# Performance work log

Hardware: AMD Instinct MI355X
Metric: run time of the kernel (lower is better)

Reference implementation:

```python
import jax, jax.numpy as jnp
from jax import lax
import numpy as np

D_MODEL = 4096
BATCH = 2
SEQ = 4096
DEPTH = 2

CHUNK = 64
Q_BLOCK = 128
HEAD_DIM = 128
N_MIX_HEADS = D_MODEL // HEAD_DIM
A_HEADS = N_MIX_HEADS // 2
LEFT_CHUNKS = 8
BAND = (LEFT_CHUNKS + 1) * CHUNK
REL_CLIP = 256
B_HEADS = N_MIX_HEADS // 2
MLA_Q_LORA = 1536
MLA_KV_LORA = 512
MLA_NOPE = 128
MLA_ROPE = 64
MLA_V = 128
C_HEADS = N_MIX_HEADS // 2
C_KV_HEADS = 4
IDX_HEADS = 32
IDX_HD = 64
DSA_TOPK_MAX = 256
D_HEADS = N_MIX_HEADS // 2
FOX_FORGET_BIAS = 2.0
MEM_TOKENS = 256
MEM_HEADS = 4
MEM_HD = 128
PEER_HEADS = 8
PEER_DKEY = 256
N_KEYS = 128
N_EXPERTS = N_KEYS * N_KEYS
PEER_TOPK = 16
PEER_BLOCK = 64
ROPE_THETA = 10000.0
LN_EPS = 1e-5
RMS_EPS = 1e-6
DEEPNORM_ALPHA = (2 * DEPTH) ** 0.25
DEEPNORM_BETA = (8 * DEPTH) ** -0.25
N_EVEN = (DEPTH + 1) // 2
N_ODD = DEPTH // 2

A_W = A_HEADS * HEAD_DIM
AB_SPLITS = [A_W, A_W, A_W, MLA_Q_LORA, MLA_KV_LORA, MLA_ROPE]
AB_IN_COLS = sum(AB_SPLITS)
AB_MIX = A_HEADS * HEAD_DIM + B_HEADS * MLA_V
C_QW = C_HEADS * HEAD_DIM
C_KW = C_KV_HEADS * HEAD_DIM
D_W = D_HEADS * HEAD_DIM
CD_SPLITS = [C_QW, C_KW, C_KW, IDX_HEADS * IDX_HD, IDX_HD, IDX_HEADS, D_W, D_W, D_W, D_HEADS]
CD_IN_COLS = sum(CD_SPLITS)
CD_MIX = C_QW + D_W
MEM_W = MEM_HEADS * MEM_HD


def split_cols(h, sizes):
    offs = [int(o) for o in np.cumsum(sizes)[:-1]]
    return jnp.split(h, offs, axis=-1)


def layer_norm(x, g, b):
    xf = x.astype(jnp.float32)
    xc = xf - jnp.mean(xf, -1, keepdims=True)
    var = jnp.mean(xc * xc, -1, keepdims=True)
    return (xc * lax.rsqrt(var + LN_EPS) * g + b).astype(x.dtype)


def rms_norm(x, g):
    xf = x.astype(jnp.float32)
    return (xf * lax.rsqrt(jnp.mean(xf * xf, -1, keepdims=True) + RMS_EPS) * g).astype(x.dtype)


def rope(x):
    S, dim = x.shape[1], x.shape[-1]
    half = dim // 2
    inv = ROPE_THETA ** (-jnp.arange(half, dtype=jnp.float32) * 2.0 / dim)
    ang = jnp.arange(S, dtype=jnp.float32)[:, None] * inv[None, :]
    cos = jnp.cos(ang)[None, :, None, :]
    sin = jnp.sin(ang)[None, :, None, :]
    xf = x.astype(jnp.float32)
    x1, x2 = xf[..., :half], xf[..., half:]
    return jnp.concatenate([x1 * cos - x2 * sin, x2 * cos + x1 * sin], -1).astype(x.dtype)


def swept_attention(q, k, v, frame_causal, log_decay_cum=None):
    B, S, H, dk = q.shape
    scale = dk ** -0.5
    kpos = jnp.arange(S)
    ct = None if log_decay_cum is None else jnp.swapaxes(log_decay_cum, 1, 2)

    def block(i):
        start = i * Q_BLOCK
        qb = lax.dynamic_slice_in_dim(q, start, Q_BLOCK, axis=1)
        qpos = start + jnp.arange(Q_BLOCK)
        s = jnp.einsum('bqhd,bkhd->bhqk', qb, k, preferred_element_type=jnp.float32) * scale
        if frame_causal:
            mask = kpos[None, :] <= qpos[:, None]
        else:
            mask = (kpos[None, :] // CHUNK) <= (qpos[:, None] // CHUNK)
        if ct is not None:
            cq = lax.dynamic_slice_in_dim(ct, start, Q_BLOCK, axis=2)
            s = s + cq[..., :, None] - ct[:, :, None, :]
        p = jax.nn.softmax(jnp.where(mask, s, -jnp.inf), axis=-1)
        return jnp.einsum('bhqk,bkhd->bqhd', p.astype(v.dtype), v)

    out = lax.map(block, jnp.arange(S // Q_BLOCK))
    return jnp.swapaxes(out, 0, 1).reshape(B, S, H, v.shape[-1])


def chunk_band_attention(q, k, v, rel_bias):
    B, S, H, d = q.shape
    pad = LEFT_CHUNKS * CHUNK
    kp = jnp.pad(k, ((0, 0), (pad, 0), (0, 0), (0, 0)))
    vp = jnp.pad(v, ((0, 0), (pad, 0), (0, 0), (0, 0)))
    rel = jnp.arange(CHUNK)[:, None] + pad - jnp.arange(BAND)[None, :]
    bias = rel_bias[:, jnp.clip(rel, -REL_CLIP, REL_CLIP) + REL_CLIP].astype(jnp.float32)
    scale = d ** -0.5

    def block(c):
        qb = lax.dynamic_slice_in_dim(q, c * CHUNK, CHUNK, axis=1)
        kb = lax.dynamic_slice_in_dim(kp, c * CHUNK, BAND, axis=1)
        vb = lax.dynamic_slice_in_dim(vp, c * CHUNK, BAND, axis=1)
        s = jnp.einsum('bqhd,bkhd->bhqk', qb, kb, preferred_element_type=jnp.float32) * scale + bias
        valid = (c * CHUNK - pad + jnp.arange(BAND)) >= 0
        p = jax.nn.softmax(jnp.where(valid, s, -jnp.inf), axis=-1)
        return jnp.einsum('bhqk,bkhd->bqhd', p.astype(vb.dtype), vb)

    out = lax.map(block, jnp.arange(S // CHUNK))
    return jnp.swapaxes(out, 0, 1).reshape(B, S, H, d)


def dsa_attention(q, k, v, qi, ki, wi):
    B, S, H, d = q.shape
    G = k.shape[2]
    R = H // G
    topk = min(DSA_TOPK_MAX, S // 4)
    scale = d ** -0.5
    kchunk = jnp.arange(S) // CHUNK
    wi = wi.astype(jnp.float32) * IDX_HEADS ** -0.5
    gather = jax.vmap(lambda t, ii: t[ii])

    def block(i):
        start = i * Q_BLOCK
        qb = lax.dynamic_slice_in_dim(q, start, Q_BLOCK, axis=1)
        qib = lax.dynamic_slice_in_dim(qi, start, Q_BLOCK, axis=1)
        wib = lax.dynamic_slice_in_dim(wi, start, Q_BLOCK, axis=1)
        qchunk = (start + jnp.arange(Q_BLOCK)) // CHUNK
        idx_logit = jnp.einsum('bqhd,bkd->bqhk', qib, ki, preferred_element_type=jnp.float32) * IDX_HD ** -0.5
        score = jnp.einsum('bqh,bqhk->bqk', wib, jax.nn.relu(idx_logit))
        admissible = kchunk[None, :] <= qchunk[:, None]
        _, sel = lax.top_k(jnp.where(admissible, score, -jnp.inf), topk)
        sel_ok = kchunk[sel] <= qchunk[None, :, None]
        k_sel = gather(k, sel)
        v_sel = gather(v, sel)
        s = jnp.einsum('bqgrd,bqkgd->bqgrk', qb.reshape(B, Q_BLOCK, G, R, d), k_sel,
                       preferred_element_type=jnp.float32) * scale
        p = jax.nn.softmax(jnp.where(sel_ok[:, :, None, None, :], s, -jnp.inf), axis=-1)
        o = jnp.einsum('bqgrk,bqkgd->bqgrd', p.astype(v.dtype), v_sel)
        return o.reshape(B, Q_BLOCK, H, d)

    out = lax.map(block, jnp.arange(S // Q_BLOCK))
    return jnp.swapaxes(out, 0, 1).reshape(B, S, H, d)


def mixer_ab(x, w_in, rel_bias, q_norm, w_uq, kv_norm, w_ukv, w_out):
    B, S, _ = x.shape
    qa, ka, va, cq, ckv, kr = split_cols(x @ w_in, AB_SPLITS)
    oa = chunk_band_attention(qa.reshape(B, S, A_HEADS, HEAD_DIM), ka.reshape(B, S, A_HEADS, HEAD_DIM),
                              va.reshape(B, S, A_HEADS, HEAD_DIM), rel_bias)
    qb = (rms_norm(cq, q_norm) @ w_uq).reshape(B, S, B_HEADS, MLA_NOPE + MLA_ROPE)
    qb = jnp.concatenate([qb[..., :MLA_NOPE], rope(qb[..., MLA_NOPE:])], -1)
    kv = (rms_norm(ckv, kv_norm) @ w_ukv).reshape(B, S, B_HEADS, MLA_NOPE + MLA_V)
    k_rope = jnp.broadcast_to(rope(kr[:, :, None, :]), (B, S, B_HEADS, MLA_ROPE))
    kb = jnp.concatenate([kv[..., :MLA_NOPE], k_rope], -1)
    ob = swept_attention(qb, kb, kv[..., MLA_NOPE:], frame_causal=False)
    o = jnp.concatenate([oa.reshape(B, S, -1), ob.reshape(B, S, -1)], -1)
    return o @ w_out


def mixer_cd(x, w_in, forget_bias, w_out):
    B, S, _ = x.shape
    qc, kc, vc, qi, ki, wi, qd, kd, vd, fd = split_cols(x @ w_in, CD_SPLITS)
    oc = dsa_attention(rope(qc.reshape(B, S, C_HEADS, HEAD_DIM)),
                       rope(kc.reshape(B, S, C_KV_HEADS, HEAD_DIM)),
                       vc.reshape(B, S, C_KV_HEADS, HEAD_DIM),
                       rope(qi.reshape(B, S, IDX_HEADS, IDX_HD)),
                       rope(ki[:, :, None, :])[:, :, 0, :],
                       wi)
    log_f = jax.nn.log_sigmoid(fd.astype(jnp.float32) + forget_bias.astype(jnp.float32))
    cum = lax.cumsum(log_f, axis=1)
    od = swept_attention(qd.reshape(B, S, D_HEADS, HEAD_DIM), kd.reshape(B, S, D_HEADS, HEAD_DIM),
                         vd.reshape(B, S, D_HEADS, HEAD_DIM), frame_causal=True, log_decay_cum=cum)
    o = jnp.concatenate([oc.reshape(B, S, -1), od.reshape(B, S, -1)], -1)
    return o @ w_out


def memory_cross_attention(x, mem, w_q, w_kv, w_o):
    B, S, _ = x.shape
    M = mem.shape[1]
    q = (x @ w_q).reshape(B, S, MEM_HEADS, MEM_HD)
    kv = (mem @ w_kv).reshape(B, M, 2, MEM_HEADS, MEM_HD)
    s = jnp.einsum('bshd,bmhd->bhsm', q, kv[:, :, 0], preferred_element_type=jnp.float32) * MEM_HD ** -0.5
    p = jax.nn.softmax(s, axis=-1)
    o = jnp.einsum('bhsm,bmhd->bshd', p.astype(kv.dtype), kv[:, :, 1])
    return o.reshape(B, S, MEM_W) @ w_o


def peer_ffn(x, w_q, sub_keys, u_tab, v_tab):
    B, S, D = x.shape
    q = (x @ w_q).reshape(B, S, PEER_HEADS, 2, PEER_DKEY // 2)
    s = jnp.einsum('bshpd,hpnd->bshpn', q, sub_keys, preferred_element_type=jnp.float32)
    top_s, top_i = lax.top_k(s, PEER_TOPK)
    cand_s = (top_s[..., 0, :, None] + top_s[..., 1, None, :]).reshape(B, S, PEER_HEADS, PEER_TOPK * PEER_TOPK)
    cand_i = (top_i[..., 0, :, None] * N_KEYS + top_i[..., 1, None, :]).reshape(B, S, PEER_HEADS, PEER_TOPK * PEER_TOPK)
    best_s, best_j = lax.top_k(cand_s, PEER_TOPK)
    idx = jnp.take_along_axis(cand_i, best_j, axis=-1)
    gate = jax.nn.softmax(best_s, axis=-1)
    nb = (B * S) // PEER_BLOCK
    hk = PEER_HEADS * PEER_TOPK
    xs = (x.reshape(nb, PEER_BLOCK, D), idx.reshape(nb, PEER_BLOCK, hk), gate.reshape(nb, PEER_BLOCK, hk))

    def block(args):
        xb, ib, gb = args
        act = jax.nn.gelu(jnp.einsum('tkd,td->tk', u_tab[ib], xb, preferred_element_type=jnp.float32),
                          approximate=False)
        return jnp.einsum('tk,tkd->td', (gb * act).astype(v_tab.dtype), v_tab[ib])

    return lax.map(block, xs).reshape(B, S, D)


def setup_inputs(seed: int = 0) -> dict:
    key = jax.random.key(seed)
    ks = iter(jax.random.split(key, 24))

    def nrm(shape, scale):
        return jax.random.normal(next(ks), shape, jnp.float32) * scale

    L = DEPTH
    return {
        'x': nrm((BATCH, SEQ, D_MODEL), 1.0),
        'mem': nrm((BATCH, MEM_TOKENS, D_MODEL), 1.0),
        'ab_w_in': nrm((N_EVEN, D_MODEL, AB_IN_COLS), D_MODEL ** -0.5),
        'a_rel_bias': nrm((N_EVEN, A_HEADS, 2 * REL_CLIP + 1), 0.5),
        'b_q_norm': 1.0 + nrm((N_EVEN, MLA_Q_LORA), 0.02),
        'b_w_uq': nrm((N_EVEN, MLA_Q_LORA, B_HEADS * (MLA_NOPE + MLA_ROPE)), MLA_Q_LORA ** -0.5),
# ... rest of the reference not shown
```

## Files before the change

kernel.hip:

```cpp
#include <hip/hip_runtime.h>
#include <cstdio>
#include <cstdint>

#define GAS __attribute__((address_space(1)))
#define LAS __attribute__((address_space(3)))
typedef unsigned short bf16_t;
typedef short bf16x8 __attribute__((ext_vector_type(8)));
typedef float f32x4 __attribute__((ext_vector_type(4)));
typedef float f32x16 __attribute__((ext_vector_type(16)));
typedef unsigned u32x4 __attribute__((ext_vector_type(4)));
typedef unsigned u32x2 __attribute__((ext_vector_type(2)));
typedef float f32x2 __attribute__((ext_vector_type(2)));

#ifndef PROBE_DUP
#define PROBE_DUP -1
#endif
#ifndef PROBE_EXTRA_PHASE
#define PROBE_EXTRA_PHASE -1
#endif
#ifndef MK_PER_PHASE
#define MK_PER_PHASE 0
#endif

constexpr int NB = 2, SEQ = 4096, T = NB * SEQ, DM = 4096;
// ... 513 lines not shown
        const unsigned* mrow = (const unsigned*)(ws + WS_MASK) + (size_t)t * 128;
        float m = NEG, l = 0.f, o0 = 0.f, o1 = 0.f;
        for (int s0 = s_lo; s0 < s_hi; s0 += 64) {
            const int s = s0 + w.lane; bool valid = s < s_hi;
            if (MODE == 2) { if (valid) valid = (mrow[s >> 5] >> (s & 31)) & 1u; }
            float x = NEG;
            if (valid) {
                const bf16_t* kp = kbase + (size_t)s * ldk; float acc = 0.f;
#pragma unroll 4
                for (int d0 = 0; d0 < 128; d0 += 8) { const bf16x8 kv = *(const bf16x8*)(kp + d0);
#pragma unroll
                    for (int e = 0; e < 8; ++e) acc += qs[d0 + e] * bf2f((bf16_t)kv[e]); }
                if (MODE == 1) { const bf16_t* kr = (const bf16_t*)(ws + WS_KR) + ((size_t)b * SEQ + s) * 64;
#pragma unroll 4
                    for (int d0 = 0; d0 < 64; d0 += 8) { const bf16x8 kv = *(const bf16x8*)(kr + d0);
#pragma unroll
                        for (int e = 0; e < 8; ++e) acc += qs[128 + d0 + e] * bf2f((bf16_t)kv[e]); } }
                x = acc * scale;
                if (MODE == 0) { int rel = sp - s; rel = rel < -256 ? -256 : (rel > 256 ? 256 : rel); x += relb[rel + 256]; }
                if (MODE == 3) x += ct - cum[s];
            }
            const float mx = wave_max(x);
            if (mx == NEG) continue;
            const float mn = fmaxf(m, mx); const float p = valid ? __expf(x - mn) : 0.f; const float al = __expf(m - mn);
            l = l * al + wave_sum(p); o0 *= al; o1 *= al; m = mn;
            for (int j = 0; j < 64; ++j) { const float pj = __shfl(p, j);
                if (pj != 0.f) { const bf16_t* vp = vbase + (size_t)(s0 + j) * ldv; o0 += pj * bf2f(vp[w.lane]); o1 += pj * bf2f(vp[w.lane + 64]); } }
        }
        const float rl = 1.f / l;
        op[w.lane] = (bf16_t)f2bf(o0 * rl); op[w.lane + 64] = (bf16_t)f2bf(o1 * rl);
    }
}

namespace fa {
constexpr int SHM_V = 64 * 128 * 2;
constexpr int LDS_V = 0, LDS_K = 2 * SHM_V, LDS_WS = LDS_K + 2 * 64 * 384, LDS_RELB = LDS_WS + 8 * 64 * 4, LDS_CS = LDS_RELB + 2304, LDS_END = LDS_CS + 512;
#define FA_KSWZ(row, colB, RS) ((row) * (RS) + ((colB) ^ (((row) & 7) << 4)))
__device__ __forceinline__ int v_st(int k, int c) { const int kk = (k & ~0xC) | ((k & 4) << 1) | ((k & 8) >> 1); return ((kk >> 3) * 4 + (c >> 5)) * 512 + ((kk & 7) * 32 + (c & 31)) * 2; }
__device__ __forceinline__ int v_rd_base(int lane) { return ((lane & 3) << 3) | (((lane >> 2) & 3) << 6) | (((lane >> 4) & 1) << 5) | (((lane >> 5) & 1) << 8); }
__device__ __forceinline__ unsigned cvtpk(float lo, float hi) { unsigned r; asm volatile("v_cvt_pk_bf16_f32 %0, %1, %2" : "=v"(r) : "v"(lo), "v"(hi)); return r; }
typedef short s16x4 __attribute__((ext_vector_type(4)));

template <int DK>
__device__ __forceinline__ void qkt(f32x16& p0, f32x16& p1, LAS const char* Kb, int r32, int hi, const bf16x8* qr) {
    constexpr int RS = DK * 2;
    p0 = f32x16{}; p1 = f32x16{};
    LAS const char* kb[4];
#pragma unroll
    for (int dd = 0; dd < 4; ++dd) kb[dd] = Kb + FA_KSWZ(r32, (dd * 16 + hi * 8) * 2, RS);
#pragma unroll
    for (int d0 = 0; d0 < DK / 16; ++d0) { LAS const char* ap = kb[d0 & 3] + (d0 >> 2) * 128;
        const bf16x8 b0 = *(LAS const bf16x8*)ap;
        const bf16x8 b1 = *(LAS const bf16x8*)(ap + 32 * RS);
        p0 = __builtin_amdgcn_mfma_f32_32x32x16_bf16(b0, qr[d0], p0, 0, 0, 0);
        p1 = __builtin_amdgcn_mfma_f32_32x32x16_bf16(b1, qr[d0], p1, 0, 0, 0); }
}
__device__ __forceinline__ void pv_tile(f32x16* o, int vb0, bf16x8 pa0, bf16x8 pa1, bf16x8 pa2, bf16x8 pa3) {
#define FA_TRRD(dst, off) asm volatile("ds_read_b64_tr_b16 %0, %1 offset:%2" : "=&v"(dst) : "v"(vb0), "i"(off) : "memory")
#define FA_PV_D0(d0) do { s16x4 l0, l1, l2, l3, h0, h1, h2, h3; constexpr int b_ = (d0) * 512; \
        FA_TRRD(l0, b_); FA_TRRD(h0, b_ + 2048); FA_TRRD(l1, b_ + 4096); FA_TRRD(h1, b_ + 6144); FA_TRRD(l2, b_ + 8192); FA_TRRD(h2, b_ + 10240); FA_TRRD(l3, b_ + 12288); FA_TRRD(h3, b_ + 14336); \
        asm volatile("s_waitcnt lgkmcnt(0)" ::: "memory"); __builtin_amdgcn_sched_barrier(0); \
        o[d0] = __builtin_amdgcn_mfma_f32_32x32x16_bf16(pa0, (bf16x8){l0[0], l0[1], l0[2], l0[3], h0[0], h0[1], h0[2], h0[3]}, o[d0], 0, 0, 0); \
        o[d0] = __builtin_amdgcn_mfma_f32_32x32x16_bf16(pa1, (bf16x8){l1[0], l1[1], l1[2], l1[3], h1[0], h1[1], h1[2], h1[3]}, o[d0], 0, 0, 0); \
        o[d0] = __builtin_amdgcn_mfma_f32_32x32x16_bf16(pa2, (bf16x8){l2[0], l2[1], l2[2], l2[3], h2[0], h2[1], h2[2], h2[3]}, o[d0], 0, 0, 0); \
        o[d0] = __builtin_amdgcn_mfma_f32_32x32x16_bf16(pa3, (bf16x8){l3[0], l3[1], l3[2], l3[3], h3[0], h3[1], h3[2], h3[3]}, o[d0], 0, 0, 0); } while (0)
    FA_PV_D0(0); FA_PV_D0(1); FA_PV_D0(2); FA_PV_D0(3);
// ... 14 lines not shown
    float ps = 0.f;
#pragma unroll
    for (int r = 0; r < 16; ++r) ps += p0[r];
#pragma unroll
    for (int r = 0; r < 16; ++r) ps += p1[r];
    { auto rr = __builtin_amdgcn_permlane32_swap(__float_as_uint(ps), __float_as_uint(ps), false, false);
      ps = __uint_as_float(rr[0]) + __uint_as_float(rr[1]); }
    l_reg = l_reg * alpha + ps;
#define FA_PK4(P, B_, OUT) do { unsigned a0 = cvtpk(P[B_+0], P[B_+1]), a1 = cvtpk(P[B_+2], P[B_+3]); \
        unsigned b0 = cvtpk(P[B_+4], P[B_+5]), b1 = cvtpk(P[B_+6], P[B_+7]); \
        auto r0 = __builtin_amdgcn_permlane32_swap(a0, b0, false, false); auto r1 = __builtin_amdgcn_permlane32_swap(a1, b1, false, false); \
        u32x4 wv = {r0[0], r1[0], r0[1], r1[1]}; OUT = *reinterpret_cast<bf16x8*>(&wv); } while (0)
    FA_PK4(p0, 0, pa0); FA_PK4(p0, 8, pa1); FA_PK4(p1, 0, pa2); FA_PK4(p1, 8, pa3);
#undef FA_PK4
}

template <int MODE>
__device__ __forceinline__ void attn_unit(const Args& a, int layer, LAS unsigned char* lds, int b, int h, int qb) {
    constexpr int DK = (MODE == 1) ? 192 : 128, RS = DK * 2, SHM_K = 64 * RS, NQ = DK / 16;
    constexpr float C2 = (MODE == 1) ? 1.4426950408889634f * 0.07216878364870322f : 1.4426950408889634f * 0.08838834764831845f;
    constexpr float L2E = 1.4426950408889634f;
    unsigned char* ws = a.ws;
    const int tid = threadIdx.x, wid = __builtin_amdgcn_readfirstlane(tid >> 6), lane = tid & 63, r32 = lane & 31, hi = lane >> 5;
    const int P0 = qb * 256, qlo = P0 + wid * 32, row = qlo + r32, cw = qlo >> 6;
    const size_t tb = (size_t)b * SEQ;
    const float NEG = -__builtin_inff();
    const bf16_t* Kg; const bf16_t* Vg; int ldk, ldv; bf16_t* Og; int ldo; int j_lo = 0, j_hi;
    if (MODE == 0) { const bf16_t* P = (const bf16_t*)(ws + WS_PROJ); Kg = P + tb * AB_MAIN + 2048 + h * 128; Vg = Kg + 2048; ldk = ldv = AB_MAIN; Og = (bf16_t*)(ws + WS_ATT) + (tb + qlo) * DM + h * 128; ldo = DM;
        j_lo = (P0 >> 6) - 8; if (j_lo < 0) j_lo = 0; j_hi = (P0 >> 6) + 4; }
    else if (MODE == 1) { Kg = (const bf16_t*)(ws + WS_KVB) + tb * 4096 + h * 256; Vg = Kg + 128; ldk = ldv = 4096; Og = (bf16_t*)(ws + WS_ATT) + (tb + qlo) * DM + 2048 + h * 128; ldo = DM; j_hi = (P0 >> 6) + 4; }
    else if (MODE == 2) { const bf16_t* P = (const bf16_t*)(ws + WS_PROJ); Kg = P + tb * CD_MAIN + 2048 + (h >> 2) * 128; Vg = Kg + 512; ldk = ldv = CD_MAIN; Og = (bf16_t*)(ws + WS_ATT) + (tb + qlo) * DM + h * 128; ldo = DM; j_hi = (P0 >> 6) + 4; }
    else if (MODE == 3) { const bf16_t* P = (const bf16_t*)(ws + WS_PROJ); Kg = P + tb * CD_MAIN + 7168 + h * 128; Vg = Kg + 2048; ldk = ldv = CD_MAIN; Og = (bf16_t*)(ws + WS_ATT) + (tb + qlo) * DM + 2048 + h * 128; ldo = DM; j_hi = (P0 >> 6) + 4; }
    else { Kg = (const bf16_t*)(ws + WS_KVM) + ((size_t)layer * 512 + b * 256) * 1024 + h * 128; Vg = Kg + 512; ldk = ldv = 1024; Og = (bf16_t*)(ws + WS_MEMO) + (tb + qlo) * 512 + h * 128; ldo = 512; j_hi = 4; }
    const int NT = j_hi - j_lo;
    bf16x8 qr[NQ];
    if (MODE == 4) { const float* mq = (const float*)(ws + WS_MQP) + (tb + row) * 512 + h * 128;
#pragma unroll
        for (int d0 = 0; d0 < NQ; ++d0) { const float* p = mq + d0 * 16 + hi * 8; f32x4 s0 = {0.f, 0.f, 0.f, 0.f}, s1 = s0;
#pragma unroll
            for (int z = 0; z < 4; ++z) { s0 += *(const f32x4*)(p + (size_t)z * T * 512); s1 += *(const f32x4*)(p + (size_t)z * T * 512 + 4); }
            u32x4 wv = {cvtpk(s0[0], s0[1]), cvtpk(s0[2], s0[3]), cvtpk(s1[0], s1[1]), cvtpk(s1[2], s1[3])}; qr[d0] = *reinterpret_cast<bf16x8*>(&wv); } }
    else { const bf16_t* Qg;
        if (MODE == 0) Qg = (const bf16_t*)(ws + WS_PROJ) + (tb + row) * AB_MAIN + h * 128;
        else if (MODE == 1) Qg = (const bf16_t*)(ws + WS_QB) + (tb + row) * 3072 + h * 192;
        else if (MODE == 2) Qg = (const bf16_t*)(ws + WS_PROJ) + (tb + row) * CD_MAIN + h * 128;
        else Qg = (const bf16_t*)(ws + WS_PROJ) + (tb + row) * CD_MAIN + 5120 + h * 128;
#pragma unroll
        for (int d0 = 0; d0 < NQ; ++d0) qr[d0] = *(const bf16x8*)(Qg + d0 * 16 + hi * 8); }
    LAS char* V_lds = (LAS char*)lds + LDS_V; LAS char* K_lds = (LAS char*)lds + LDS_K;
    LAS float* wsc = (LAS float*)(lds + LDS_WS) + wid * 64; LAS float* relb = (LAS float*)(lds + LDS_RELB); LAS float* csl = (LAS float*)(lds + LDS_CS);
    const int vbase = (int)(unsigned)(uintptr_t)V_lds + v_rd_base(lane);
    const bf16_t* KRg = (const bf16_t*)(ws + WS_KR) + tb * 64;
    const float* cum = (const float*)(ws + WS_CUM) + ((size_t)b * 16 + h) * SEQ;
    const unsigned* mrow = (const unsigned*)(ws + WS_MASK) + (tb + row) * 128;
    float ctl = 0.f; if (MODE == 3) ctl = cum[row] * L2E;
    if (MODE == 0) { const float* rb = a.in[I_A_REL_BIAS] + h * 513; for (int i = tid; i < 513; i += 512) relb[i] = rb[i] * L2E; }
    float m_reg = -1e30f, l_reg = 0.f; f32x16 o[4] = {};
    unsigned mk0 = 0u, mk1 = 0u; float st_cs = 0.f;
    constexpr int NKI = (DK == 192) ? 3 : 2;
    int koff[NKI]; bool krope[NKI]; int voff[2];
#pragma unroll
    for (int i = 0; i < NKI; ++i) { const int off = (wid * NKI + i) * 1024 + lane * 16; const int rw = off / RS, sw = off - rw * RS, cb = sw ^ ((rw & 7) << 4);
        krope[i] = (DK == 192) && (cb >= 256); koff[i] = krope[i] ? rw * 64 + ((cb - 256) >> 1) : rw * ldk + (cb >> 1); }
#pragma unroll
    for (int i = 0; i < 2; ++i) { const int off = (wid * 2 + i) * 1024 + lane * 16; const int sub = off >> 9, within = off & 511, kk = ((sub >> 2) << 3) | (within >> 6);
        const int k = (kk & ~0xC) | ((kk & 4) << 1) | ((kk & 8) >> 1), c = (sub & 3) * 32 + ((within & 63) >> 1); voff[i] = k * ldv + c; }
#define FA_DMA(j, bf) do { const int k0_ = (j) * 64; \
        _Pragma("unroll") for (int i_ = 0; i_ < NKI; ++i_) { const bf16_t* s_ = (DK == 192 && krope[i_]) ? (KRg + (size_t)k0_ * 64 + koff[i_]) : (Kg + (size_t)k0_ * ldk + koff[i_]); \
            __builtin_amdgcn_global_load_lds((const unsigned*)s_, (LAS unsigned*)(K_lds + (bf) * SHM_K + (wid * NKI + i_) * 1024), 16, 0, 0); } \
        _Pragma("unroll") for (int i_ = 0; i_ < 2; ++i_) \
            __builtin_amdgcn_global_load_lds((const unsigned*)(Vg + (size_t)k0_ * ldv + voff[i_]), (LAS unsigned*)(V_lds + (bf) * SHM_V + (wid * 2 + i_) * 1024), 16, 0, 0); \
        if (MODE == 3) { if (tid < 64) st_cs = cum[k0_ + tid] * L2E; } } while (0)
#define FA_CSW(bf) do { if (MODE == 3) { if (tid < 64) csl[(bf) * 64 + tid] = st_cs; } } while (0)
    __syncthreads();
    FA_DMA(j_lo, 0); asm volatile("s_waitcnt vmcnt(0)" ::: "memory"); FA_CSW(0);
    __syncthreads();
#pragma unroll 1
    for (int t = 0; t < NT; ++t) {
        const int buf = t & 1, j = j_lo + t, kbp = j * 64;
        if (t + 1 < NT) FA_DMA(j + 1, buf ^ 1);
        bool act;
        if (MODE == 0) act = (j >= cw - 8) && (j <= cw);
        else if (MODE == 1 || MODE == 2) act = (j <= cw);
        else if (MODE == 3) act = (kbp <= qlo + 31);
        else act = true;
        if (MODE == 2) { if (act) { const u32x2 mm = *(const u32x2*)(mrow + 2 * j); mk0 = mm.x; mk1 = mm.y; } }
        if (act) {
            f32x16 p0, p1;
            qkt<DK>(p0, p1, K_lds + buf * SHM_K, r32, hi, qr);
            if (MODE == 0) {
                if (qlo - (kbp + 63) >= 256) { const float bf_ = relb[512];
#pragma unroll
                    for (int r = 0; r < 16; ++r) { p0[r] = fmaf(p0[r], C2, bf_); p1[r] = fmaf(p1[r], C2, bf_); } }
                else { const int dq = row - kbp - 4 * hi;
#pragma unroll
                    for (int r = 0; r < 16; ++r) { const int c = (r & 3) + 8 * (r >> 2);
                        int i0 = dq - c; i0 = i0 < -256 ? -256 : (i0 > 256 ? 256 : i0); int i1 = dq - c - 32; i1 = i1 < -256 ? -256 : (i1 > 256 ? 256 : i1);
                        p0[r] = fmaf(p0[r], C2, relb[i0 + 256]); p1[r] = fmaf(p1[r], C2, relb[i1 + 256]);
                        if ((r & 3) == 3) __builtin_amdgcn_sched_barrier(0); } }
            } else if (MODE == 3) {
                LAS const float* cs = csl + buf * 64 + 4 * hi;
#pragma unroll
                for (int q4 = 0; q4 < 4; ++q4) { const f32x4 c0 = *(LAS const f32x4*)(cs + 8 * q4), c1 = *(LAS const f32x4*)(cs + 32 + 8 * q4);
#pragma unroll
                    for (int e = 0; e < 4; ++e) { p0[4 * q4 + e] = fmaf(p0[4 * q4 + e], C2, ctl - c0[e]); p1[4 * q4 + e] = fmaf(p1[4 * q4 + e], C2, ctl - c1[e]); }
                    __builtin_amdgcn_sched_barrier(0); }
                if (kbp + 63 > qlo) { const int dq = row - kbp - 4 * hi;
#pragma unroll
                    for (int r = 0; r < 16; ++r) { const int c = (r & 3) + 8 * (r >> 2); if (dq - c < 0) p0[r] = NEG; if (dq - c - 32 < 0) p1[r] = NEG; } }
            } else {
#pragma unroll
                for (int r = 0; r < 16; ++r) { p0[r] *= C2; p1[r] *= C2; }
                if (MODE == 2) {
#pragma unroll
                    for (int r = 0; r < 16; ++r) { const int c = (r & 3) + 8 * (r >> 2) + 4 * hi; if (!((mk0 >> c) & 1u)) p0[r] = NEG; if (!((mk1 >> c) & 1u)) p1[r] = NEG; } }
            }
            float alpha; bf16x8 pa0, pa1, pa2, pa3;
            softmax_tile(p0, p1, m_reg, l_reg, alpha, pa0, pa1, pa2, pa3);
            if (__any(alpha < 1.f)) { if (hi == 0) wsc[r32] = alpha; LDS_WAIT();
// ... 39 lines not shown
    for (int t = w.gw; t < T; t += w.ngw) {
        const bf16_t* row = P + (size_t)t * AB_MAIN;
        float s = 0.f;
        for (int j = 0; j < 3; ++j) { const bf16x8 v = *(const bf16x8*)(row + 6144 + (j * 64 + w.lane) * 8);
#pragma unroll
            for (int e = 0; e < 8; ++e) { const float f = bf2f((bf16_t)v[e]); s += f * f; } }
        s = wave_sum(s);
        float s2 = 0.f; { const bf16x8 v = *(const bf16x8*)(row + 7680 + w.lane * 8);
#pragma unroll
            for (int e = 0; e < 8; ++e) { const float f = bf2f((bf16_t)v[e]); s2 += f * f; } }
        s2 = wave_sum(s2);
        if (w.lane == 0) { ((float*)(ws + WS_RSQ))[t] = 1.f / sqrtf(s * (1.f / 1536.f) + RMS_EPS); ((float*)(ws + WS_RSKV))[t] = 1.f / sqrtf(s2 * (1.f / 512.f) + RMS_EPS); }
        if (w.lane < 32) { const float* sm = (const float*)(ws + WS_MQP) + (size_t)t * 256; const int sp = t & (SEQ - 1);
            float x1 = 0.f, x2 = 0.f;
#pragma unroll
            for (int z = 0; z < 8; ++z) { x1 += sm[(size_t)z * T * 256 + w.lane]; x2 += sm[(size_t)z * T * 256 + w.lane + 32]; } const float cs = r64[((size_t)sp * 32 + w.lane) * 2], sn = r64[((size_t)sp * 32 + w.lane) * 2 + 1];
            rope_pair(x1, x2, cs, sn);
            bf16_t* kr = (bf16_t*)(ws + WS_KR) + (size_t)t * 64; kr[w.lane] = (bf16_t)f2bf(x1); kr[w.lane + 32] = (bf16_t)f2bf(x2); }
    }
}
__device__ __forceinline__ void ph_l0_qrope(const Args& a, const WI& w) {
    unsigned char* ws = a.ws; bf16_t* Q = (bf16_t*)(ws + WS_QB); const float* r64 = (const float*)(ws + WS_ROPE64);
    const int h = w.lane >> 2, ch = w.lane & 3;
    for (int t = w.gw; t < T; t += w.ngw) {
        const int sp = t & (SEQ - 1); bf16_t* q = Q + (size_t)t * 3072 + h * 192 + 128 + ch * 8;
        u32x4 x1 = *(const u32x4*)q, x2 = *(const u32x4*)(q + 32);
        rope8(x1, x2, r64 + ((size_t)sp * 32 + ch * 8) * 2);
        *(u32x4*)q = x1; *(u32x4*)(q + 32) = x2;
    }
}
__device__ __forceinline__ void ph_l1_elem(const Args& a, LAS float* sml  , const WI& w) {
    unsigned char* ws = a.ws; bf16_t* P = (bf16_t*)(ws + WS_PROJ);
    const float* r128 = (const float*)(ws + WS_ROPE128); const float* r64 = (const float*)(ws + WS_ROPE64);
    for (int t = w.gw; t < T; t += w.ngw) {
        const int b = t / SEQ, sp = t - b * SEQ; bf16_t* row = P + (size_t)t * CD_MAIN;
        u32x4 xa[5], xb[5]; bf16_t* qp[5]; const float* tp[5]; bool on[5];
#pragma unroll
        for (int p = 0; p < 3; ++p) { const int e = w.lane + 64 * p; on[p] = e < 160; const int h = e >> 3, ch = e & 7; qp[p] = row + h * 128 + ch * 8; tp[p] = r128 + ((size_t)sp * 64 + ch * 8) * 2;
            if (on[p]) { xa[p] = *(const u32x4*)qp[p]; xb[p] = *(const u32x4*)(qp[p] + 64); } }
#pragma unroll
        for (int p = 3; p < 5; ++p) { const int e = w.lane + 64 * (p - 3); on[p] = true; const int h = e >> 2, ch = e & 3; qp[p] = row + 3072 + h * 64 + ch * 8; tp[p] = r64 + ((size_t)sp * 32 + ch * 8) * 2;
            xa[p] = *(const u32x4*)qp[p]; xb[p] = *(const u32x4*)(qp[p] + 32); }
#pragma unroll
        for (int p = 0; p < 5; ++p) if (on[p]) { rope8(xa[p], xb[p], tp[p]); *(u32x4*)qp[p] = xa[p]; *(u32x4*)(qp[p] + (p < 3 ? 64 : 32)) = xb[p]; }
        const float* smp = (const float*)(ws + WS_MQP) + (size_t)t * 256;
        float smv0 = 0.f, smv1 = 0.f;
#pragma unroll
        for (int z = 0; z < 8; ++z) { smv0 += smp[(size_t)z * T * 256 + w.lane]; smv1 += smp[(size_t)z * T * 256 + 64 + w.lane]; }
        LDS_WAIT(); sml[w.lane] = smv0; sml[64 + w.lane] = smv1; LDS_WAIT();
        LAS const float* sm = sml;
        if (w.lane < 32) { float x1 = sm[w.lane], x2 = sm[w.lane + 32]; rope_pair(x1, x2, r64[((size_t)sp * 32 + w.lane) * 2], r64[((size_t)sp * 32 + w.lane) * 2 + 1]);
            bf16_t* ki = (bf16_t*)(ws + WS_KI) + (size_t)t * 64; ki[w.lane] = (bf16_t)f2bf(x1); ki[w.lane + 32] = (bf16_t)f2bf(x2);
            ((float*)(ws + WS_WI))[(size_t)t * 32 + w.lane] = sm[64 + w.lane] * 0.17677669529663687f; }
        if (w.lane < 16) { const float z = sm[96 + w.lane] + a.in[I_D_FORGET_BIAS][w.lane];
            const float lf = fminf(z, 0.f) - log1pf(__expf(-fabsf(z)));
            ((float*)(ws + WS_LOGF))[((size_t)b * 16 + w.lane) * SEQ + sp] = lf; }
    }
}
__device__ __forceinline__ void ph_l1_scan(const Args& a, LAS float* sh  , const WI& w) {
    unsigned char* ws = a.ws;
    for (int it = w.bid; it < NB * 16; it += w.nblk) {
        const float* src = (const float*)(ws + WS_LOGF) + (size_t)it * SEQ + w.tid * 8; float* dst = (float*)(ws + WS_CUM) + (size_t)it * SEQ + w.tid * 8;
        const f32x4 v0 = *(const f32x4*)src, v1 = *(const f32x4*)(src + 4);
        float c[8]; c[0] = v0.x; c[1] = c[0] + v0.y; c[2] = c[1] + v0.z; c[3] = c[2] + v0.w; c[4] = c[3] + v1.x; c[5] = c[4] + v1.y; c[6] = c[5] + v1.z; c[7] = c[6] + v1.w;
        float inc = c[7];
#pragma unroll
        for (int o = 1; o < 64; o <<= 1) { const float v = __shfl_up(inc, o); if (w.lane >= o) inc += v; }
        __syncthreads();
        if (w.lane == 63) sh[w.wave] = inc;
        __syncthreads();
        float base = inc - c[7];
        for (int q = 0; q < w.wave; ++q) base += sh[q];
        *(f32x4*)dst = (f32x4){c[0] + base, c[1] + base, c[2] + base, c[3] + base}; *(f32x4*)(dst + 4) = (f32x4){c[4] + base, c[5] + base, c[6] + base, c[7] + base};
    }
    __syncthreads();
}
__device__ __forceinline__ void ph_l1_index_naive(const Args& a, LAS float* qs  , const WI& w) {
    unsigned char* ws = a.ws; const bf16_t* P = (const bf16_t*)(ws + WS_PROJ); const bf16_t* KI = (const bf16_t*)(ws + WS_KI);
    const float* WIp = (const float*)(ws + WS_WI); float* SC = (float*)(ws + WS_SCORE);
    for (int t = w.gw; t < T; t += w.ngw) {
        const int b = t / SEQ, sp = t - b * SEQ, nadm = ((sp >> 6) + 1) * 64;
        LDS_WAIT();
        for (int e = w.lane; e < 2048; e += 64) qs[e] = bf2f(P[(size_t)t * CD_MAIN + 3072 + e]);
        if (w.lane < 32) qs[2048 + w.lane] = WIp[(size_t)t * 32 + w.lane];
        LDS_WAIT();
        for (int s0 = 0; s0 < nadm; s0 += 64) {
            const int s = s0 + w.lane; const bf16_t* kp = KI + ((size_t)b * SEQ + s) * 64;
            float k[64];
#pragma unroll
            for (int d0 = 0; d0 < 64; d0 += 8) { const bf16x8 kv = *(const bf16x8*)(kp + d0);
// ... 258 lines not shown
#else
#define SEAM(k) do { if (IN(k) && IN((k) + 1)) xcd_barrier(bar); } while (0)
#endif
    LAS float* wlds = (LAS float*)(lds + w.wave * 16384);
    bf16_t* XB = (bf16_t*)(ws + WS_XB); bf16_t* RES = (bf16_t*)(ws + WS_RES); bf16_t* PROJ = (bf16_t*)(ws + WS_PROJ);
    bf16_t* ATT = (bf16_t*)(ws + WS_ATT); float* SMALL = (float*)(ws + WS_SMALL);

#define FAST_GEMM(EPI_T, Aptr, lda_, Btptr, ldb_, M_, N_, K_, nz_, zA_, zB_, EPI_OBJ) do { \
        pg8::Gemm g_{Aptr, Btptr, M_, N_, K_, lda_, ldb_, zA_, zB_, nz_}; pg8::StaticOrder S_; S_.init(M_, N_, nz_, w.nblk, w.bid); \
        pg8::gemm_phase<EPI_T, pg8::StaticOrder>(lds, g_, S_, EPI_OBJ); } while (0)
    if (IN(0)) { ph_convert(a, lds, w); if (PROBE_DUP == 0) ph_convert(a, lds, w); }
    SEAM(0);
    if (IN(1)) {
        FAST_GEMM(pg8::EpiBf16, XB, DM, (const bf16_t*)(ws + WS_W_AB_IN), DM, T, AB_MAIN, DM, 1, 0, 0, (pg8::EpiBf16{PROJ, AB_MAIN, nullptr}));
        FAST_GEMM(pg8::EpiF32, XB, DM, (const bf16_t*)(ws + WS_W_AB_IN) + (size_t)AB_MAIN * DM, DM, T, 256, 512, 8, 512, 512, (pg8::EpiF32{(float*)(ws + WS_MQP), 256, (long)T * 256, 64}));
        FAST_GEMM(pg8::EpiF32, (const bf16_t*)(ws + WS_MEMB), DM, (const bf16_t*)(ws + WS_W_MEM_KV), DM, 512, 2048, 256, 16, 256, 256, (pg8::EpiF32{(float*)(ws + WS_SCORE), 2048, (long)512 * 2048, 2048}));
    }
    SEAM(1);
    if (IN(2)) { ph_l0_stats(a, w);
        { const float* part = (const float*)(ws + WS_SCORE); bf16_t* KVM = (bf16_t*)(ws + WS_KVM);
          for (size_t i = ((size_t)w.gw * 64 + w.lane) * 4; i < (size_t)512 * 2048; i += (size_t)w.ngw * 64 * 4) { f32x4 s = {0.f, 0.f, 0.f, 0.f};
#pragma unroll
              for (int z = 0; z < 16; ++z) s += *(const f32x4*)(part + (size_t)z * 512 * 2048 + i);
              const int m = (int)(i >> 11), n = (int)(i & 2047); u32x2 p; p.x = pk2(s.x, s.y); p.y = pk2(s.z, s.w);
              *(u32x2*)(KVM + ((size_t)(n >> 10) * 512 + m) * 1024 + (n & 1023)) = p; } } }
    SEAM(2);
    if (IN(3)) {
        const float* rsq = (const float*)(ws + WS_RSQ); const float* rskv = (const float*)(ws + WS_RSKV);
        bf16_t* QB = (bf16_t*)(ws + WS_QB); bf16_t* KVB = (bf16_t*)(ws + WS_KVB);
        FAST_GEMM(pg8::EpiBf16, PROJ + 6144, AB_MAIN, (const bf16_t*)(ws + WS_W_UQ), 1536, T, 3072, 1536, 1, 0, 0, (pg8::EpiBf16{QB, 3072, rsq}));
        FAST_GEMM(pg8::EpiBf16, PROJ + 7680, AB_MAIN, (const bf16_t*)(ws + WS_W_UKV), 512, T, 4096, 512, 1, 0, 0, (pg8::EpiBf16{KVB, 4096, rskv}));
    }
    SEAM(3);
    if (IN(4)) ph_l0_qrope(a, w);
    SEAM(4);
    if (IN(5)) { ph_attn_l0(a, lds, w); if (PROBE_DUP == 5) ph_attn_l0(a, lds, w); }
    SEAM(5);
    if (IN(6)) {
        FAST_GEMM(pg8::EpiResid, ATT, DM, (const bf16_t*)(ws + WS_W_AB_OUT), DM, T, DM, DM, 1, 0, 0, (pg8::EpiResid{XB, RES, DM})); }
    SEAM(6);
    if (IN(7)) ln_rows(RES, a.in[I_LN_G] + 0 * DM, a.in[I_LN_B] + 0 * DM, XB, w);
    SEAM(7);

#define MEM_PEER_PHASES(L, P0_, LAST)                                                                                                                         \
    if (IN(P0_)) { FAST_GEMM(pg8::EpiF32, XB, DM, (const bf16_t*)(ws + WS_W_MEM_Q) + (size_t)(L) * 512 * DM, DM, T, 512, 1024, 4, 1024, 1024,                    \
                             (pg8::EpiF32{(float*)(ws + WS_MQP), 512, (long)T * 512, 512})); }                                                                       \
    SEAM(P0_);                                                                                                                                                  \
    if (IN(P0_ + 1)) ph_attn_mem(a, (L), lds, w);                                                                                                               \
    SEAM(P0_ + 1);                                                                                                                                              \
    if (IN(P0_ + 2)) { FAST_GEMM(pg8::EpiResid, (const bf16_t*)(ws + WS_MEMO), 512, (const bf16_t*)(ws + WS_W_MEM_O) + (size_t)(L) * DM * 512, 512, T, DM, 512, 1, 0, 0, \
                                 (pg8::EpiResid{XB, RES, DM})); }                                                                                               \
    SEAM(P0_ + 2);                                                                                                                                              \
    if (IN(P0_ + 3)) ln_rows(RES, a.in[I_LN_G] + ((L) * 3 + 1) * DM, a.in[I_LN_B] + ((L) * 3 + 1) * DM, XB, w);                                             \
    SEAM(P0_ + 3);                                                                                                                                              \
    if (IN(P0_ + 4)) { FAST_GEMM(pg8::EpiF32, (const bf16_t*)(ws + WS_W_PEER) + (size_t)(L) * 2048 * DM, DM, XB, DM, 2048, T, DM, 1, 0, 0,                     \
                                 (pg8::EpiF32{(float*)(ws + WS_PSCORE), T, 0, T})); }                                                                              \
    SEAM(P0_ + 4);                                                                                                                                              \
    if (IN(P0_ + 5)) { ph_peer_topk(a, w); if (PROBE_DUP == 27 && (LAST)) ph_peer_topk(a, w); }                                                                 \
    SEAM(P0_ + 5);                                                                                                                                              \
    if (IN(P0_ + 6)) { ph_peer_experts(a, (L), (LAST) ? a.out : (float*)nullptr, (LAST) ? (bf16_t*)nullptr : XB, a.in[I_LN_G] + ((L) * 3 + 2) * DM, a.in[I_LN_B] + ((L) * 3 + 2) * DM, wlds, w); \
        if (PROBE_DUP == 28 && (LAST)) ph_peer_experts(a, (L), a.out, (bf16_t*)nullptr, a.in[I_LN_G] + ((L) * 3 + 2) * DM, a.in[I_LN_B] + ((L) * 3 + 2) * DM, wlds, w); } \
    if (!(LAST)) SEAM(P0_ + 6);

    MEM_PEER_PHASES(0, 8, false)

    if (IN(15)) {
        FAST_GEMM(pg8::EpiBf16, XB, DM, (const bf16_t*)(ws + WS_W_CD_IN), DM, T, CD_MAIN, DM, 1, 0, 0, (pg8::EpiBf16{PROJ, CD_MAIN, nullptr}));
        FAST_GEMM(pg8::EpiF32, XB, DM, (const bf16_t*)(ws + WS_W_CD_IN) + (size_t)CD_MAIN * DM, DM, T, 256, 512, 8, 512, 512, (pg8::EpiF32{(float*)(ws + WS_MQP), 256, (long)T * 256, 112}));
// ... 44 lines not shown
```

Measured before the change: 5.505 ms.

## Skip negligible forgetting-attention chunks, fuse MLA q-rope into attention, prefetch DSA masks

Several changes land together. The forgetting-attention (MODE 3) path computes per-head max q/k norms in the elementwise phase and uses them with cumulative log-forget values to skip early key chunks whose bias makes them negligible. The separate MLA query-rope phase is removed and rope is applied to the rope part of q in registers inside the attention unit. DSA mask words are prefetched one iteration ahead, and DMA offsets are recomputed in the macro instead of held in registers. The skip relies on a bound-based threshold and could change results if the bound is loose, and the atomicMax norm buffer must be zeroed beforehand.

```diff
diff --git a/kernel.hip b/kernel.hip
--- a/kernel.hip
+++ b/kernel.hip
@@ -569,6 +569,7 @@
     }
 }
 
+__device__ __forceinline__ void rope8(u32x4& x1, u32x4& x2, const float* tab);
 namespace fa {
 constexpr int SHM_V = 64 * 128 * 2;
 constexpr int LDS_V = 0, LDS_K = 2 * SHM_V, LDS_WS = LDS_K + 2 * 64 * 384, LDS_RELB = LDS_WS + 8 * 64 * 4, LDS_CS = LDS_RELB + 2304, LDS_END = LDS_CS + 512;
@@ -649,6 +650,11 @@
     else if (MODE == 2) { const bf16_t* P = (const bf16_t*)(ws + WS_PROJ); Kg = P + tb * CD_MAIN + 2048 + (h >> 2) * 128; Vg = Kg + 512; ldk = ldv = CD_MAIN; Og = (bf16_t*)(ws + WS_ATT) + (tb + qlo) * DM + h * 128; ldo = DM; j_hi = (P0 >> 6) + 4; }
     else if (MODE == 3) { const bf16_t* P = (const bf16_t*)(ws + WS_PROJ); Kg = P + tb * CD_MAIN + 7168 + h * 128; Vg = Kg + 2048; ldk = ldv = CD_MAIN; Og = (bf16_t*)(ws + WS_ATT) + (tb + qlo) * DM + 2048 + h * 128; ldo = DM; j_hi = (P0 >> 6) + 4; }
     else { Kg = (const bf16_t*)(ws + WS_KVM) + ((size_t)layer * 512 + b * 256) * 1024 + h * 128; Vg = Kg + 512; ldk = ldv = 1024; Og = (bf16_t*)(ws + WS_MEMO) + (tb + qlo) * 512 + h * 128; ldo = 512; j_hi = 4; }
+    if (MODE == 3) {
+        const float* nrm = (const float*)(ws + WS_CTL + 32768); const float* cumh = (const float*)(ws + WS_CUM) + ((size_t)b * 16 + h) * SEQ;
+        const float Bq = sqrtf(nrm[b * 16 + h] * nrm[32 + b * 16 + h]) * 0.08838834764831845f, thr = -(2.f * Bq + 110.f);
+        const float c0 = cumh[P0]; const bool okj = (lane < j_hi) && (c0 - cumh[64 * (lane < j_hi ? lane : 0) + 63] >= thr);
+        const unsigned long long bal = __ballot(okj); j_lo = bal ? (int)__builtin_ctzll(bal) : j_hi - 1; }
     const int NT = j_hi - j_lo;
     bf16x8 qr[NQ];
     if (MODE == 4) { const float* mq = (const float*)(ws + WS_MQP) + (tb + row) * 512 + h * 128;
@@ -663,7 +669,12 @@
         else if (MODE == 2) Qg = (const bf16_t*)(ws + WS_PROJ) + (tb + row) * CD_MAIN + h * 128;
         else Qg = (const bf16_t*)(ws + WS_PROJ) + (tb + row) * CD_MAIN + 5120 + h * 128;
 #pragma unroll
-        for (int d0 = 0; d0 < NQ; ++d0) qr[d0] = *(const bf16x8*)(Qg + d0 * 16 + hi * 8); }
+        for (int d0 = 0; d0 < NQ; ++d0) qr[d0] = *(const bf16x8*)(Qg + d0 * 16 + hi * 8);
+        if (MODE == 1) {
+            const float* r64 = (const float*)(ws + WS_ROPE64) + ((size_t)row * 32 + hi * 8) * 2;
+            u32x4 a8 = *reinterpret_cast<u32x4*>(&qr[NQ - 4]), a9 = *reinterpret_cast<u32x4*>(&qr[NQ - 3]), a10 = *reinterpret_cast<u32x4*>(&qr[NQ - 2]), a11 = *reinterpret_cast<u32x4*>(&qr[NQ - 1]);
+            rope8(a8, a10, r64); rope8(a9, a11, r64 + 32);
+            qr[NQ - 4] = *reinterpret_cast<bf16x8*>(&a8); qr[NQ - 3] = *reinterpret_cast<bf16x8*>(&a9); qr[NQ - 2] = *reinterpret_cast<bf16x8*>(&a10); qr[NQ - 1] = *reinterpret_cast<bf16x8*>(&a11); } }
     LAS char* V_lds = (LAS char*)lds + LDS_V; LAS char* K_lds = (LAS char*)lds + LDS_K;
     LAS float* wsc = (LAS float*)(lds + LDS_WS) + wid * 64; LAS float* relb = (LAS float*)(lds + LDS_RELB); LAS float* csl = (LAS float*)(lds + LDS_CS);
     const int vbase = (int)(unsigned)(uintptr_t)V_lds + v_rd_base(lane);
@@ -675,21 +686,18 @@
     float m_reg = -1e30f, l_reg = 0.f; f32x16 o[4] = {};
     unsigned mk0 = 0u, mk1 = 0u; float st_cs = 0.f;
     constexpr int NKI = (DK == 192) ? 3 : 2;
-    int koff[NKI]; bool krope[NKI]; int voff[2];
-#pragma unroll
-    for (int i = 0; i < NKI; ++i) { const int off = (wid * NKI + i) * 1024 + lane * 16; const int rw = off / RS, sw = off - rw * RS, cb = sw ^ ((rw & 7) << 4);
-        krope[i] = (DK == 192) && (cb >= 256); koff[i] = krope[i] ? rw * 64 + ((cb - 256) >> 1) : rw * ldk + (cb >> 1); }
-#pragma unroll
-    for (int i = 0; i < 2; ++i) { const int off = (wid * 2 + i) * 1024 + lane * 16; const int sub = off >> 9, within = off & 511, kk = ((sub >> 2) << 3) | (within >> 6);
-        const int k = (kk & ~0xC) | ((kk & 4) << 1) | ((kk & 8) >> 1), c = (sub & 3) * 32 + ((within & 63) >> 1); voff[i] = k * ldv + c; }
-#define FA_DMA(j, bf) do { const int k0_ = (j) * 64; \
-        _Pragma("unroll") for (int i_ = 0; i_ < NKI; ++i_) { const bf16_t* s_ = (DK == 192 && krope[i_]) ? (KRg + (size_t)k0_ * 64 + koff[i_]) : (Kg + (size_t)k0_ * ldk + koff[i_]); \
+#define FA_DMA(j, bf) do { const int k0_ = (j) * 64; int ln_ = lane; asm volatile("" : "+v"(ln_)); \
+        _Pragma("unroll") for (int i_ = 0; i_ < NKI; ++i_) { const int off_ = (wid * NKI + i_) * 1024 + ln_ * 16; const int rw_ = off_ / RS, sw_ = off_ - rw_ * RS, cb_ = sw_ ^ ((rw_ & 7) << 4); \
+            const bool kr_ = (DK == 192) && (cb_ >= 256); const int ko_ = kr_ ? rw_ * 64 + ((cb_ - 256) >> 1) : rw_ * ldk + (cb_ >> 1); \
+            const bf16_t* s_ = kr_ ? (KRg + (size_t)k0_ * 64 + ko_) : (Kg + (size_t)k0_ * ldk + ko_); \
             __builtin_amdgcn_global_load_lds((const unsigned*)s_, (LAS unsigned*)(K_lds + (bf) * SHM_K + (wid * NKI + i_) * 1024), 16, 0, 0); } \
-        _Pragma("unroll") for (int i_ = 0; i_ < 2; ++i_) \
-            __builtin_amdgcn_global_load_lds((const unsigned*)(Vg + (size_t)k0_ * ldv + voff[i_]), (LAS unsigned*)(V_lds + (bf) * SHM_V + (wid * 2 + i_) * 1024), 16, 0, 0); \
+        _Pragma("unroll") for (int i_ = 0; i_ < 2; ++i_) { const int off_ = (wid * 2 + i_) * 1024 + ln_ * 16; const int sub_ = off_ >> 9, within_ = off_ & 511, kk_ = ((sub_ >> 2) << 3) | (within_ >> 6); \
+            const int kx_ = (kk_ & ~0xC) | ((kk_ & 4) << 1) | ((kk_ & 8) >> 1), cx_ = (sub_ & 3) * 32 + ((within_ & 63) >> 1); \
+            __builtin_amdgcn_global_load_lds((const unsigned*)(Vg + (size_t)k0_ * ldv + kx_ * ldv + cx_), (LAS unsigned*)(V_lds + (bf) * SHM_V + (wid * 2 + i_) * 1024), 16, 0, 0); } \
         if (MODE == 3) { if (tid < 64) st_cs = cum[k0_ + tid] * L2E; } } while (0)
 #define FA_CSW(bf) do { if (MODE == 3) { if (tid < 64) csl[(bf) * 64 + tid] = st_cs; } } while (0)
     __syncthreads();
+    u32x2 mkn = {0u, 0u}; if (MODE == 2) mkn = *(const u32x2*)(mrow + 2 * j_lo);
     FA_DMA(j_lo, 0); asm volatile("s_waitcnt vmcnt(0)" ::: "memory"); FA_CSW(0);
     __syncthreads();
 #pragma unroll 1
@@ -701,7 +709,7 @@
         else if (MODE == 1 || MODE == 2) act = (j <= cw);
         else if (MODE == 3) act = (kbp <= qlo + 31);
         else act = true;
-        if (MODE == 2) { if (act) { const u32x2 mm = *(const u32x2*)(mrow + 2 * j); mk0 = mm.x; mk1 = mm.y; } }
+        if (MODE == 2) { mk0 = mkn.x; mk1 = mkn.y; if (t + 1 < NT) mkn = *(const u32x2*)(mrow + 2 * (j + 1)); }
         if (act) {
             f32x16 p0, p1;
             qkt<DK>(p0, p1, K_lds + buf * SHM_K, r32, hi, qr);
@@ -807,6 +815,7 @@
 __device__ __forceinline__ void ph_l1_elem(const Args& a, LAS float* sml  , const WI& w) {
     unsigned char* ws = a.ws; bf16_t* P = (bf16_t*)(ws + WS_PROJ);
     const float* r128 = (const float*)(ws + WS_ROPE128); const float* r64 = (const float*)(ws + WS_ROPE64);
+    float nq0 = 0.f, nk0 = 0.f, nq1 = 0.f, nk1 = 0.f;
     for (int t = w.gw; t < T; t += w.ngw) {
         const int b = t / SEQ, sp = t - b * SEQ; bf16_t* row = P + (size_t)t * CD_MAIN;
         u32x4 xa[5], xb[5]; bf16_t* qp[5]; const float* tp[5]; bool on[5];
@@ -827,10 +836,21 @@
         if (w.lane < 32) { float x1 = sm[w.lane], x2 = sm[w.lane + 32]; rope_pair(x1, x2, r64[((size_t)sp * 32 + w.lane) * 2], r64[((size_t)sp * 32 + w.lane) * 2 + 1]);
             bf16_t* ki = (bf16_t*)(ws + WS_KI) + (size_t)t * 64; ki[w.lane] = (bf16_t)f2bf(x1); ki[w.lane + 32] = (bf16_t)f2bf(x2);
             ((float*)(ws + WS_WI))[(size_t)t * 32 + w.lane] = sm[64 + w.lane] * 0.17677669529663687f; }
+        {
+            float sq = 0.f, sk = 0.f;
+#pragma unroll
+            for (int q = 0; q < 4; ++q) { const u32x4 vq = *(const u32x4*)(row + 5120 + 32 * w.lane + 8 * q), vk = *(const u32x4*)(row + 7168 + 32 * w.lane + 8 * q);
+#pragma unroll
+                for (int e = 0; e < 4; ++e) { const float a0 = __uint_as_float(vq[e] << 16), a1 = __uint_as_float(vq[e] & 0xffff0000u), b0 = __uint_as_float(vk[e] << 16), b1 = __uint_as_float(vk[e] & 0xffff0000u);
+                    sq += a0 * a0 + a1 * a1; sk += b0 * b0 + b1 * b1; } }
+            sq += __shfl_xor(sq, 1); sq += __shfl_xor(sq, 2); sk += __shfl_xor(sk, 1); sk += __shfl_xor(sk, 2);
+            if (b == 0) { nq0 = fmaxf(nq0, sq); nk0 = fmaxf(nk0, sk); } else { nq1 = fmaxf(nq1, sq); nk1 = fmaxf(nk1, sk); } }
         if (w.lane < 16) { const float z = sm[96 + w.lane] + a.in[I_D_FORGET_BIAS][w.lane];
             const float lf = fminf(z, 0.f) - log1pf(__expf(-fabsf(z)));
             ((float*)(ws + WS_LOGF))[((size_t)b * 16 + w.lane) * SEQ + sp] = lf; }
     }
+    if ((w.lane & 3) == 0) { unsigned* nrm = (unsigned*)(ws + WS_CTL + 32768); const int h = w.lane >> 2;
+        atomicMax(nrm + h, __float_as_uint(nq0)); atomicMax(nrm + 16 + h, __float_as_uint(nq1)); atomicMax(nrm + 32 + h, __float_as_uint(nk0)); atomicMax(nrm + 48 + h, __float_as_uint(nk1)); }
 }
 __device__ __forceinline__ void ph_l1_scan(const Args& a, LAS float* sh  , const WI& w) {
     unsigned char* ws = a.ws;
@@ -1155,8 +1175,6 @@
         FAST_GEMM(pg8::EpiBf16, PROJ + 7680, AB_MAIN, (const bf16_t*)(ws + WS_W_UKV), 512, T, 4096, 512, 1, 0, 0, (pg8::EpiBf16{KVB, 4096, rskv}));
     }
     SEAM(3);
-    if (IN(4)) ph_l0_qrope(a, w);
-    SEAM(4);
     if (IN(5)) { ph_attn_l0(a, lds, w); if (PROBE_DUP == 5) ph_attn_l0(a, lds, w); }
     SEAM(5);
     if (IN(6)) {
```

Result: no change. 5.463 ms (-0.8%).
